# Kernel tuning notes

Hardware: AMD Instinct MI355X
Metric: run time of the kernel (lower is better)

Reference implementation:

```python
import math
import jax, jax.numpy as jnp
from jax import lax
import numpy as np

D_MODEL = 1024
BATCH = 4
SEQ = 8192
DEPTH = 2
DEC_BATCH = 8
DEC_SEQ = 32
PAST_LEN = 2048

CHUNK = 64
N_MEM = 256
Q_BLOCK = 128
EPS = 1e-6
N_EVEN = (DEPTH + 1) // 2
N_ODD = DEPTH // 2
H_A = 4
DK_A = 128
DV_A = 128
W_A = H_A * DV_A
H_B = 4
DK_B = 64
DV_B = 2 * DK_B
W_B = H_B * DV_B
H_X = 4
DH_X = 128
W_X = H_X * DH_X
W_C = D_MODEL
CONV_W = 31
ALIBI_SLOPES = tuple(2.0 ** (-8.0 * (h + 1) / H_B) for h in range(H_B))
SPLIT_EVEN = (H_A * DK_A, H_A * DK_A, W_A, W_A, W_A, H_A, H_A, 2 * H_B * DK_B, 2 * H_B * DK_B, W_B, W_B, W_X, W_X)
N_IN_EVEN = sum(SPLIT_EVEN)
SPLIT_ODD = (W_C, W_C, W_C, W_X, W_X)
N_IN_ODD = sum(SPLIT_ODD)


def lambda_init(layer):
    return 0.8 - 0.6 * math.exp(-0.3 * layer)


def rmsnorm(x, g):
    xf = x.astype(jnp.float32)
    y = xf * lax.rsqrt(jnp.mean(xf * xf, axis=-1, keepdims=True) + EPS)
    return (y * g.astype(jnp.float32)).astype(x.dtype)


def layernorm(x, g, b):
    xf = x.astype(jnp.float32)
    mu = jnp.mean(xf, axis=-1, keepdims=True)
    var = jnp.mean(jnp.square(xf - mu), axis=-1, keepdims=True)
    y = (xf - mu) * lax.rsqrt(var + EPS) * g.astype(jnp.float32) + b.astype(jnp.float32)
    return y.astype(x.dtype)


def split_cols(y, sizes):
    idx = [int(i) for i in np.cumsum(sizes)[:-1]]
    return jnp.split(y, idx, axis=-1)


def mlstm_chunk(state, inp):
    C0, n0, m0 = state
    q, k, v, ig, lf = inp
    L = q.shape[1]
    b = jnp.cumsum(lf, axis=1).transpose(0, 2, 1)
    it = ig.transpose(0, 2, 1)
    causal = jnp.tril(jnp.ones((L, L), dtype=bool))
    logw = jnp.where(causal, b[..., :, None] - b[..., None, :] + it[..., None, :], -jnp.inf)
    g = b + m0[..., None]
    m = jnp.maximum(g, jnp.max(logw, axis=-1))
    w_intra = jnp.exp(logw - m[..., None])
    w_inter = jnp.exp(g - m)
    s = jnp.einsum('blhd,bshd->bhls', q, k) * w_intra
    num = w_inter[..., None] * jnp.einsum('blhd,bhde->bhle', q, C0) + jnp.einsum('bhls,bshe->bhle', s, v)
    den = w_inter * jnp.einsum('blhd,bhd->bhl', q, n0) + jnp.sum(s, axis=-1)
    h = num / jnp.maximum(jnp.abs(den), jnp.exp(-m))[..., None]
    m_last = m[..., -1]
    decay = jnp.exp(g[..., -1] - m_last)
    w_end = jnp.exp(b[..., -1:] - b + it - m_last[..., None])
    C1 = decay[..., None, None] * C0 + jnp.einsum('bhs,bshd,bshe->bhde', w_end, k, v)
    n1 = decay[..., None] * n0 + jnp.einsum('bhs,bshd->bhd', w_end, k)
    return (C1, n1, m_last), h.transpose(0, 2, 1, 3)


def diff_attn_core(q, k, v, qpos, kpos, lam):
    s = jnp.einsum('bqhcd,bkhcd->bhcqk', q, k).astype(jnp.float32) * (DK_B ** -0.5)
    slopes = jnp.array(ALIBI_SLOPES, dtype=jnp.float32)
    dist = jnp.abs(qpos[:, None] - kpos[None, :]).astype(jnp.float32)
    s = s - slopes[:, None, None, None] * dist
    visible = (kpos // CHUNK)[None, :] <= (qpos // CHUNK)[:, None]
    s = jnp.where(visible, s, -jnp.inf)
    p = jax.nn.softmax(s, axis=-1)
    w = p[:, :, 0] - lam * p[:, :, 1]
    return jnp.einsum('bhqk,bkhd->bqhd', w.astype(v.dtype), v)


def diff_attn_prompt(q, k, v, lam):
    bsz, S = q.shape[0], q.shape[1]
    nb = S // Q_BLOCK
    qb = q.reshape(bsz, nb, Q_BLOCK, H_B, 2, DK_B).swapaxes(0, 1)
    kpos = jnp.arange(S)

    def block(args):
        qblk, j = args
        qpos = j * Q_BLOCK + jnp.arange(Q_BLOCK)
        return diff_attn_core(qblk, k, v, qpos, kpos, lam)

    o = lax.map(block, (qb, jnp.arange(nb)))
    return o.swapaxes(0, 1).reshape(bsz, S, H_B, DV_B)


def memory_kv(mem, g, w_kv, kg):
    bsz, M = mem.shape[0], mem.shape[1]
    kv = rmsnorm(mem, g) @ w_kv
    k, v = jnp.split(kv, 2, axis=-1)
    k = rmsnorm(k.reshape(bsz, M, H_X, DH_X), kg)
    return k, v.reshape(bsz, M, H_X, DH_X)


def cross_attn(q, mem_k, mem_v):
    bsz, L = q.shape[0], q.shape[1]
    s = jnp.einsum('blhd,bmhd->bhlm', q, mem_k.astype(q.dtype)).astype(jnp.float32) * (DH_X ** -0.5)
    p = jax.nn.softmax(s, axis=-1).astype(mem_v.dtype)
    return jnp.einsum('bhlm,bmhd->blhd', p, mem_v).reshape(bsz, L, W_X)


def even_layer(x, mem_k, mem_v, hist, norm_g, w_in, b_ig, b_fg, mlstm_g, qn_g, kn_g,
               lq1, lk1, lq2, lk2, subln_g, w_out, xq_g, lam_init):
    f32 = jnp.float32
    bsz, L = x.shape[0], x.shape[1]
    y = rmsnorm(x, norm_g) @ w_in
    aq, ak, av, ao, az, ai, af, bq, bk, bv, bz, xq, xz = split_cols(y, SPLIT_EVEN)
    qa = aq.reshape(bsz, L, H_A, DK_A).astype(f32)
    ka = ak.reshape(bsz, L, H_A, DK_A).astype(f32) * (DK_A ** -0.5)
    va = av.reshape(bsz, L, H_A, DV_A).astype(f32)
    ig = ai.astype(f32) + b_ig.astype(f32)
    lf = jax.nn.log_sigmoid(af.astype(f32) + b_fg.astype(f32))
    qb = rmsnorm(bq.reshape(bsz, L, H_B, 2, DK_B), qn_g)
    kb = rmsnorm(bk.reshape(bsz, L, H_B, 2, DK_B), kn_g)
    vb = bv.reshape(bsz, L, H_B, DV_B)
    lam = (jnp.exp(jnp.sum(lq1.astype(f32) * lk1.astype(f32)))
           - jnp.exp(jnp.sum(lq2.astype(f32) * lk2.astype(f32))) + lam_init)
    if hist is None:
        state0 = (jnp.zeros((bsz, H_A, DK_A, DV_A), f32), jnp.zeros((bsz, H_A, DK_A), f32),
                  jnp.zeros((bsz, H_A), f32))
        n_chunks = L // CHUNK

        def to_chunks(a):
            return a.reshape(bsz, n_chunks, CHUNK, *a.shape[2:]).swapaxes(0, 1)

        state1, ha = lax.scan(mlstm_chunk, state0, tuple(to_chunks(a) for a in (qa, ka, va, ig, lf)))
        ha = ha.swapaxes(0, 1).reshape(bsz, L, H_A, DV_A)
        ob = diff_attn_prompt(qb, kb, vb, lam)
    else:
        k_past, v_past, C0, n0, m0 = hist
        state1, ha = mlstm_chunk((C0.astype(f32), n0.astype(f32), m0.astype(f32)), (qa, ka, va, ig, lf))
        P = k_past.shape[1]
        k_all = jnp.concatenate([k_past.reshape(bsz, P, H_B, 2, DK_B).astype(kb.dtype), kb], axis=1)
        v_all = jnp.concatenate([v_past.astype(vb.dtype), vb], axis=1)
        ob = diff_attn_core(qb, k_all, v_all, P + jnp.arange(L), jnp.arange(P + L), lam)
    oa = rmsnorm(ha, mlstm_g) * jax.nn.sigmoid(ao.astype(f32)).reshape(bsz, L, H_A, DV_A)
    ob = rmsnorm(ob, subln_g) * (1.0 - lam_init)
    ox = cross_attn(rmsnorm(xq.reshape(bsz, L, H_X, DH_X), xq_g), mem_k, mem_v)
    mixed = jnp.concatenate([
        oa.reshape(bsz, L, W_A).astype(x.dtype) * jax.nn.silu(az),
        ob.reshape(bsz, L, W_B) * jax.nn.silu(bz),
        ox.astype(x.dtype) * jax.nn.silu(xz)], axis=-1)
    C1, n1, m1 = state1
    return x + mixed @ w_out, kb.reshape(bsz, L, H_B, 2 * DK_B), vb, C1, n1, m1


def odd_layer(x, mem_k, mem_v, conv_hist, norm_g, w_in, conv_w, conv_b, ln_g, ln_b, w_out, xq_g):
    bsz, L = x.shape[0], x.shape[1]
    y = rmsnorm(x, norm_g) @ w_in
    cu, cg, cz, xq, xz = split_cols(y, SPLIT_ODD)
    u = cu * jax.nn.sigmoid(cg)
    if conv_hist is None:
        u_pad = jnp.pad(u, ((0, 0), (CONV_W - 1, 0), (0, 0)))
    else:
        u_pad = jnp.concatenate([conv_hist.astype(u.dtype), u], axis=1)
    c = lax.conv_general_dilated(u_pad, conv_w.astype(u.dtype)[:, None, :], (1,), 'VALID',
                                 dimension_numbers=('NWC', 'WIO', 'NWC'),
                                 feature_group_count=W_C) + conv_b
    c = jax.nn.silu(layernorm(c, ln_g, ln_b))
    ox = cross_attn(rmsnorm(xq.reshape(bsz, L, H_X, DH_X), xq_g), mem_k, mem_v)
    mixed = jnp.concatenate([c * jax.nn.silu(cz), ox.astype(x.dtype) * jax.nn.silu(xz)], axis=-1)
    return x + mixed @ w_out, u_pad[:, -(CONV_W - 1):]


def setup_inputs(seed: int = 0) -> dict:
    key = jax.random.key(seed)
    keys = iter(jax.random.split(key, 48))

    def nrm(shape, scale):
        return jax.random.normal(next(keys), shape, jnp.float32) * scale

    def gain(shape):
        return 1.0 + nrm(shape, 0.02)

    d_in_a = W_A + W_B + W_X
    d_in_c = W_C + W_X
    return {
        'x_prompt': nrm((BATCH, SEQ, D_MODEL), 1.0),
        'x_sample': nrm((DEC_BATCH, DEC_SEQ, D_MODEL), 1.0),
        'mem_prompt': nrm((BATCH, N_MEM, D_MODEL), 1.0),
        'cache_xk': nrm((DEPTH, DEC_BATCH, N_MEM, H_X, DH_X), 1.0),
        'cache_xv': nrm((DEPTH, DEC_BATCH, N_MEM, H_X, DH_X), 1.0),
        'cache_k': nrm((N_EVEN, DEC_BATCH, PAST_LEN, H_B, 2 * DK_B), 1.0),
        'cache_v': nrm((N_EVEN, DEC_BATCH, PAST_LEN, H_B, DV_B), 1.0),
        'state_C': nrm((N_EVEN, DEC_BATCH, H_A, DK_A, DV_A), 0.5),
        'state_n': nrm((N_EVEN, DEC_BATCH, H_A, DK_A), 0.3),
        'state_m': nrm((N_EVEN, DEC_BATCH, H_A), 0.5),
        'state_conv': nrm((N_ODD, DEC_BATCH, CONV_W - 1, W_C), 0.5),
        'norm_g': gain((DEPTH, D_MODEL)),
        'w_in_a': nrm((N_EVEN, D_MODEL, N_IN_EVEN), D_MODEL ** -0.5),
        'b_ig': nrm((N_EVEN, H_A), 0.1),
        'b_fg': jnp.linspace(3.0, 6.0, H_A, dtype=jnp.float32)[None, :] + nrm((N_EVEN, H_A), 0.1),
        'mlstm_norm_g': gain((N_EVEN, H_A, DV_A)),
        'qn_g': gain((N_EVEN, DK_B)),
        'kn_g': gain((N_EVEN, DK_B)),
        'lam_q1': nrm((N_EVEN, DK_B), 0.1),
        'lam_k1': nrm((N_EVEN, DK_B), 0.1),
        'lam_q2': nrm((N_EVEN, DK_B), 0.1),
        'lam_k2': nrm((N_EVEN, DK_B), 0.1),
        'subln_g': gain((N_EVEN, DV_B)),
        'w_out_a': nrm((N_EVEN, d_in_a, D_MODEL), d_in_a ** -0.5),
        'w_in_c': nrm((N_ODD, D_MODEL, N_IN_ODD), D_MODEL ** -0.5),
        'conv_w': nrm((N_ODD, CONV_W, W_C), CONV_W ** -0.5),
        'conv_b': nrm((N_ODD, W_C), 0.02),
        'conv_ln_g': gain((N_ODD, W_C)),
# ... rest of the reference not shown
```

## Files before the change

### kernel.hip

```cpp
#include <hip/hip_runtime.h>
#include <hip/hip_cooperative_groups.h>
#include <stdint.h>
#include <stdio.h>
namespace cg = cooperative_groups;

typedef unsigned short u16;
using bf16x8 = __attribute__((ext_vector_type(8))) short;
using f32x4  = __attribute__((ext_vector_type(4))) float;
using f32x16 = __attribute__((ext_vector_type(16))) float;
using u32x4  = __attribute__((ext_vector_type(4))) unsigned;
using u32x2  = __attribute__((ext_vector_type(2))) unsigned;
#define LAS __attribute__((address_space(3)))
#define DEVI __device__ __forceinline__

constexpr int NTOKP = 32768, NTOKS = 256, NTOK = 33024;
constexpr int SEQ = 8192, LSAMP = 32, PAST = 2048, SKP = 2112;
constexpr size_t SEG = (size_t)NTOK * 512;
constexpr int NPAD_A = 5760;
constexpr float EPS = 1e-6f;
constexpr float LOG2E = 1.4426950408889634f;
constexpr size_t O_YP = 0, O_PXK = 33816576, O_PXV = 34865152, O_PK = 35913728, O_PV = 52690944,
  O_PC = 69468160, O_PN = 69730304, O_PM = 69732352, O_PCONV = 69732368, O_SK = 69855248, O_SV = 69986320,
  O_SC = 70117392, O_SN = 70641680, O_SM = 70645776, O_SCONV = 70645808;

// ... 262 lines not shown
    st_bf8(dst + (size_t)c * ldt + r0, v);
  }
}

DEVI void epi_in_a(const Params& p, LAS char* lds, int brow, int n) {
  const LAS float* Cs = (const LAS float*)lds;
  const int tid = threadIdx.x, cgp = tid & 15, c0 = cgp * 8;
  const bool samp = brow >= NTOKP;
  const int seg = n >> 2, hd = n & 3;
  if (n >= 4 && n < 12) {
    u16* base = (n < 8 ? p.KaT : p.VaT);
    const float sc = (n < 8 ? 0.08838834764831845f : 1.f);
    if (!samp) { const int b = brow >> 13, t0 = brow & 8191; store_transposed(lds, base + ((size_t)(b * 4 + hd) * 128) * SEQ + t0, SEQ, sc); }
    else {
      const int c = tid & 127, rh = (tid >> 7) * 64;
#pragma unroll
      for (int it = 0; it < 8; ++it) {
        const int r0 = rh + it * 8; const int bs = ((brow - NTOKP) + r0) >> 5, t0 = r0 & 31;
        float v[8];
#pragma unroll
        for (int j = 0; j < 8; ++j) v[j] = Cs[(r0 + j) * 132 + c] * sc;
        st_bf8(base + (size_t)NTOKP * 512 + ((size_t)(bs * 4 + hd) * 128 + c) * 32 + t0, v);
      }
    }
  }
  if (seg == 7) {
    if (!samp) { const int b = brow >> 13, t0 = brow & 8191; store_transposed(lds, p.VbT + ((size_t)(b * 4 + hd) * 128) * SEQ + t0, SEQ, 1.f); }
    else {
      const int c = tid & 127, rh = (tid >> 7) * 64;
#pragma unroll
      for (int it = 0; it < 8; ++it) {
        const int r0 = rh + it * 8; const int bs = ((brow - NTOKP) + r0) >> 5, t0 = r0 & 31;
        float v[8];
#pragma unroll
        for (int j = 0; j < 8; ++j) v[j] = Cs[(r0 + j) * 132 + c];
        st_bf8(p.VsT + ((size_t)(bs * 4 + hd) * 128 + c) * SKP + PAST + t0, v);
      }
    }
  }
  float gn[8];
  {
    const float* gp = nullptr;
    if (n >= 20 && n < 24) gp = p.in[16] + (c0 & 63);
    else if (n >= 24 && n < 28) gp = p.in[17] + (c0 & 63);
    else if (n >= 36 && n < 40) gp = p.in[32] + c0;
    else if (n == 44) gp = (cgp == 0) ? nullptr : nullptr;
#pragma unroll
    for (int j = 0; j < 8; ++j) gn[j] = gp ? gp[j] : 0.f;
    if (n == 44) {
#pragma unroll
      for (int j = 0; j < 4; ++j) { gn[j] = p.in[13][j]; gn[4 + j] = p.in[14][j]; }
    }
  }
#pragma unroll 1
  for (int it = 0; it < 8; ++it) {
    const int r = it * 16 + (tid >> 4);
    const size_t grow = (size_t)brow + r;
    float v[8];
#pragma unroll
    for (int j = 0; j < 8; ++j) v[j] = Cs[r * 132 + c0 + j];
    if (n < 4) { st_bf8(p.Qa + grow * 512 + hd * 128 + c0, v); }
    else if (n < 8) {
#pragma unroll
      for (int j = 0; j < 8; ++j) v[j] *= 0.08838834764831845f;
      st_bf8(p.Ka + grow * 512 + hd * 128 + c0, v);
    }
    else if (n < 12) {   }
    else if (n < 20) {
      if (cgp < 8) {
        float g[8];
#pragma unroll
        for (int j = 0; j < 8; ++j) g[j] = sigmoidf_(v[j]) * siluf_(Cs[r * 132 + 64 + c0 + j]);
        st_bf8(p.Ga + grow * 512 + (n - 12) * 64 + c0, g);
      }
    }
    else if (n < 28) {
      float ss = 0.f;
#pragma unroll
      for (int j = 0; j < 8; ++j) ss += v[j] * v[j];
      ss += __shfl_xor(ss, 1); ss += __shfl_xor(ss, 2); ss += __shfl_xor(ss, 4);
      const float rs = rsqrtf(ss * (1.f / 64.f) + EPS);
      const float* g = gn;
      if (n < 24) {
#pragma unroll
        for (int j = 0; j < 8; ++j) v[j] = v[j] * rs * g[j] * (0.125f * LOG2E);
        st_bf8(p.Qb + grow * 512 + hd * 128 + c0, v);
      } else {
#pragma unroll
        for (int j = 0; j < 8; ++j) v[j] = v[j] * rs * g[j];
        if (!samp) { st_f8(p.out + O_PK + grow * 512 + hd * 128 + c0, v); st_bf8(p.Kb + grow * 512 + hd * 128 + c0, v); }
        else {
          const int sr = (int)grow - NTOKP, bs = sr >> 5, t = sr & 31;
          st_f8(p.out + O_SK + (size_t)sr * 512 + hd * 128 + c0, v);
          st_bf8(p.Ks + ((size_t)(bs * SKP + PAST + t)) * 512 + hd * 128 + c0, v);
        }
      }
    }
    else if (n < 32) {
      if (!samp) st_f8(p.out + O_PV + grow * 512 + hd * 128 + c0, v);
      else st_f8(p.out + O_SV + (size_t)((int)grow - NTOKP) * 512 + hd * 128 + c0, v);
    }
    else if (n < 36) {
#pragma unroll
      for (int j = 0; j < 8; ++j) v[j] = siluf_(v[j]);
      st_bf8(p.Gb + grow * 512 + hd * 128 + c0, v);
    }
    else if (n < 40) {
      float ss = 0.f;
#pragma unroll
      for (int j = 0; j < 8; ++j) ss += v[j] * v[j];
      ss += __shfl_xor(ss, 1); ss += __shfl_xor(ss, 2); ss += __shfl_xor(ss, 4); ss += __shfl_xor(ss, 8);
      const float rs = rsqrtf(ss * (1.f / 128.f) + EPS);
      const float* g = gn;
#pragma unroll
      for (int j = 0; j < 8; ++j) v[j] = v[j] * rs * g[j] * (0.08838834764831845f * LOG2E);
      st_bf8(p.Qx + grow * 512 + hd * 128 + c0, v);
    }
    else if (n < 44) {
#pragma unroll
      for (int j = 0; j < 8; ++j) v[j] = siluf_(v[j]);
      st_bf8(p.Gx + grow * 512 + hd * 128 + c0, v);
    }
    else {
      if (cgp == 0) {
        float g[8];
#pragma unroll
        for (int j = 0; j < 4; ++j) { g[j] = v[j] + gn[j]; g[4 + j] = logsigmoidf_(v[4 + j] + gn[4 + j]); }
        st_f8(p.gates + grow * 8, g);
      }
    }
  }
}

DEVI void epi_mem(const Params& p, LAS char* lds, int l, int brow, int n) {
  const LAS float* Cs = (const LAS float*)lds;
  const int tid = threadIdx.x, cgp = tid & 15, c0 = cgp * 8;
  const int hd = n & 3;
  if (n >= 4) {
    const int b = brow >> 8, m0 = brow & 255;
    store_transposed(lds, p.XVT + ((size_t)((l * 12 + b) * 4 + hd) * 128) * 256 + m0, 256, 1.f);
  }
  float gk[8];
#pragma unroll
  for (int j = 0; j < 8; ++j) gk[j] = p.in[33][l * 128 + c0 + j];
#pragma unroll 1
  for (int it = 0; it < 8; ++it) {
    const int r = it * 16 + (tid >> 4);
    const size_t grow = (size_t)brow + r;
    float v[8];
#pragma unroll
    for (int j = 0; j < 8; ++j) v[j] = Cs[r * 132 + c0 + j];
    if (n < 4) {
      float ss = 0.f;
#pragma unroll
      for (int j = 0; j < 8; ++j) ss += v[j] * v[j];
      ss += __shfl_xor(ss, 1); ss += __shfl_xor(ss, 2); ss += __shfl_xor(ss, 4); ss += __shfl_xor(ss, 8);
      const float rs = rsqrtf(ss * (1.f / 128.f) + EPS);
      const float* g = gk;
#pragma unroll
      for (int j = 0; j < 8; ++j) v[j] = v[j] * rs * g[j];
      st_f8(p.out + O_PXK + ((size_t)l * 1024 + grow) * 512 + hd * 128 + c0, v);
      const int b = (int)grow >> 8, m = (int)grow & 255;
      st_bf8(p.XK + ((size_t)((l * 12 + b) * 256 + m)) * 512 + hd * 128 + c0, v);
    } else {
      st_f8(p.out + O_PXV + ((size_t)l * 1024 + grow) * 512 + hd * 128 + c0, v);
    }
  }
}

DEVI void load_resid(const Params& p, int layer, int brow, int n, float4 (&ra)[8], float4 (&rb)[8]) {
  const int tid = threadIdx.x, c0 = (tid & 15) * 8;
#pragma unroll
  for (int it = 0; it < 8; ++it) {
    const size_t grow = (size_t)brow + it * 16 + (tid >> 4);
    const float* res;
    if (layer == 0) res = (grow < NTOKP ? p.in[0] + grow * 1024 : p.in[1] + (grow - NTOKP) * 1024) + n * 128 + c0;
    else res = p.out + grow * 1024 + n * 128 + c0;
    ra[it] = reinterpret_cast<const float4*>(res)[0]; rb[it] = reinterpret_cast<const float4*>(res)[1];
  }
}
DEVI void epi_out(const Params& p, LAS char* lds, int layer, int brow, int n, const float4 (&ra)[8], const float4 (&rb)[8]) {
  const LAS float* Cs = (const LAS float*)lds;
  const int tid = threadIdx.x, cgp = tid & 15, c0 = cgp * 8;
#pragma unroll
  for (int q = 0; q < 8; ++q) {
    const int r = q * 16 + (tid >> 4);
    const size_t grow = (size_t)brow + r;
    float v[8];
#pragma unroll
    for (int j = 0; j < 8; ++j) v[j] = Cs[r * 132 + c0 + j];
    v[0] += ra[q].x; v[1] += ra[q].y; v[2] += ra[q].z; v[3] += ra[q].w; v[4] += rb[q].x; v[5] += rb[q].y; v[6] += rb[q].z; v[7] += rb[q].w;
    st_f8(p.out + grow * 1024 + n * 128 + c0, v);
    if (layer == 0) {
      st_bf8(p.xb + grow * 1024 + n * 128 + c0, v);
      float ss = 0.f;
#pragma unroll
      for (int j = 0; j < 8; ++j) ss += v[j] * v[j];
      ss += __shfl_xor(ss, 1); ss += __shfl_xor(ss, 2); ss += __shfl_xor(ss, 4); ss += __shfl_xor(ss, 8);
      if (cgp == 0) atomicAdd(p.ssq1 + grow, ss);
    }
  }
}

DEVI void epi_in_c(const Params& p, LAS char* lds, int brow, int n) {
  const LAS float* Cs = (const LAS float*)lds;
  const int tid = threadIdx.x, cgp = tid & 15, c0 = cgp * 8;
  u16* U = p.Qa;
  u16* Gc = p.KaT;
  float gx[8];
#pragma unroll
  for (int j = 0; j < 8; ++j) gx[j] = p.in[32][128 + c0 + j];
#pragma unroll 1
  for (int it = 0; it < 8; ++it) {
    const int r = it * 16 + (tid >> 4);
    const size_t grow = (size_t)brow + r;
    float v[8];
#pragma unroll
    for (int j = 0; j < 8; ++j) v[j] = Cs[r * 132 + c0 + j];
    if (n < 16) {
      if (cgp < 8) {
        float u[8];
#pragma unroll
        for (int j = 0; j < 8; ++j) u[j] = v[j] * sigmoidf_(Cs[r * 132 + 64 + c0 + j]);
        st_bf8(U + grow * 1024 + n * 64 + c0, u);
        if (grow < NTOKP) { const int t = (int)grow & 8191, b = (int)grow >> 13; if (t >= SEQ - 30) st_f8(p.out + O_PCONV + ((size_t)(b * 30 + t - (SEQ - 30))) * 1024 + n * 64 + c0, u); }
        else { const int sr = (int)grow - NTOKP, t = sr & 31, b = sr >> 5; if (t >= 2) st_f8(p.out + O_SCONV + ((size_t)(b * 30 + t - 2)) * 1024 + n * 64 + c0, u); }
      }
    } else if (n < 24) {
#pragma unroll
      for (int j = 0; j < 8; ++j) v[j] = siluf_(v[j]);
      st_bf8(Gc + grow * 1024 + (n - 16) * 128 + c0, v);
    } else if (n < 28) {
      float ss = 0.f;
#pragma unroll
      for (int j = 0; j < 8; ++j) ss += v[j] * v[j];
      ss += __shfl_xor(ss, 1); ss += __shfl_xor(ss, 2); ss += __shfl_xor(ss, 4); ss += __shfl_xor(ss, 8);
      const float rs = rsqrtf(ss * (1.f / 128.f) + EPS);
      const float* g = gx;
#pragma unroll
      for (int j = 0; j < 8; ++j) v[j] = v[j] * rs * g[j] * (0.08838834764831845f * LOG2E);
      st_bf8(p.Qx + grow * 512 + (n - 24) * 128 + c0, v);
    } else {
#pragma unroll
      for (int j = 0; j < 8; ++j) v[j] = siluf_(v[j]);
      st_bf8(p.Gx + grow * 512 + (n - 28) * 128 + c0, v);
    }
  }
}

DEVI void gemm_core(LAS char* lds, const u16* A0, const u16* A1, const u16* A2, int lda0, int lda1, int lda2, int segK,
                    const u16* Bt, int K, int brow, int bcol, f32x16 (&acc)[4][2]) {
  const int tid = threadIdx.x, lane = tid & 63, w = tid >> 6, wr = w >> 1, wc = w & 1, r = lane & 31, h = lane >> 5;
#pragma unroll
  for (int i = 0; i < 4; ++i)
#pragma unroll
    for (int j = 0; j < 2; ++j)
#pragma unroll
      for (int e = 0; e < 16; ++e) acc[i][j][e] = 0.f;
  const int nkt = K / 64;
  auto stage_part = [=](int kt, int buf, int part) __attribute__((always_inline)) {
    const int k0 = kt * 64;
    const int seg = k0 / segK;
    const u16* Ab = (seg == 0 ? A0 : (seg == 1 ? A1 : A2)) + (k0 - seg * segK);
    const int lda = (seg == 0 ? lda0 : (seg == 1 ? lda1 : lda2));
    LAS char* sa = lds + buf * 49152;
// ... 69 lines not shown
    for (int e = 0; e < 16; ++e) {
      const int row = 32 * (2 * (i & 1) + wr) + crow(e, h);
      const float s = scaled ? RS[128 * (i >> 1) + row] : 1.f;
#pragma unroll
      for (int jj = 0; jj < 2; ++jj) Cs[row * 132 + 32 * (2 * jj + wc) + r] = acc[i][jj][e] * s;
    }
  }
}

DEVI void gemm_tile_run(const Params& p, LAS char* lds, int which, int aux, int mt, int n, f32x16 (&acc)[4][2]) {
  const int brow = mt * 256, bcol = n * 128;
  const float* rsc = nullptr; int mode = 0;
  if (which == 0) { gemm_core(lds, p.xb, p.xb, p.xb, 1024, 1024, 1024, 1024, p.WtInA, 1024, brow, bcol, acc); rsc = p.rs0; mode = 1; }
  else if (which == 1) gemm_core(lds, p.Ga, p.Gb, p.Gx, 512, 512, 512, 512, p.WtOutA, 1536, brow, bcol, acc);
  else if (which == 2) { gemm_core(lds, p.xb, p.xb, p.xb, 1024, 1024, 1024, 1024, p.WtInC, 1024, brow, bcol, acc); rsc = p.ssq1; mode = 2; }
  else if (which == 3) gemm_core(lds, p.KaT, p.KaT + 512, p.Gx, 1024, 1024, 512, 512, p.WtOutC, 1536, brow, bcol, acc);
  else { gemm_core(lds, p.memb, p.memb, p.memb, 1024, 1024, 1024, 1024, p.WtMem + (size_t)aux * 1024 * 1024, 1024, brow, bcol, acc); rsc = p.rsmem; mode = 1; }
  lds_barrier();
  if (mode) {
    float sc = rsc[brow + threadIdx.x];
    if (mode == 2) sc = rsqrtf(sc * (1.f / 1024.f) + EPS);
    ((LAS float*)(lds + 135168))[threadIdx.x] = sc;
    lds_barrier();
  }
  if (which == 1 || which == 3) {
    float4 ra0[8], rb0[8], ra1[8], rb1[8];
    load_resid(p, which == 1 ? 0 : 1, brow, n, ra0, rb0);
    load_resid(p, which == 1 ? 0 : 1, brow + 128, n, ra1, rb1);
    stage_all(lds, acc, false);
    lds_barrier();
    epi_out(p, lds, which == 1 ? 0 : 1, brow, n, ra0, rb0);
    epi_out(p, lds + 67584, which == 1 ? 0 : 1, brow + 128, n, ra1, rb1);
    return;
  }
  stage_all(lds, acc, mode != 0);
  lds_barrier();
#pragma unroll 1
  for (int sub = 0; sub < 2; ++sub) {
    LAS char* cs = lds + sub * 67584;
    const int sr = brow + 128 * sub;
    if (which == 0) epi_in_a(p, cs, sr, n);
    else if (which == 2) epi_in_c(p, cs, sr, n);
    else epi_mem(p, cs, aux, sr, n);
  }
}

template <int which>
DEVI void phase_gemm(const Params& p, LAS char* lds) {
  constexpr int nN = (which == 0 ? 45 : (which == 2 ? 32 : 8));
  constexpr int ntiles = 128 * nN;
  const int G = gridDim.x;
  const int xcd = blockIdx.x & 7, lb = blockIdx.x >> 3, slots = G >> 3;
  f32x16 acc[4][2];
  int round = 0, t_extra = blockIdx.x;
  bool main_done = false;
  for (;;) {
    int mt, n;
    if (!main_done) {
      const int q = lb + slots * round; ++round;
      const int L = 32 * (xcd + 8 * (q >> 5)) + (q & 31);
      if (L >= ntiles) { main_done = true; continue; }
      const int mg = L / (4 * nN), rem = L - mg * 4 * nN;
      n = rem >> 2; mt = mg * 4 + (rem & 3);
    } else {
      if (t_extra >= nN) break;
      mt = 128; n = t_extra; t_extra += G;
    }
    gemm_tile_run(p, lds, which, 0, mt, n, acc);
  }
  if (which == 0) {
    for (int t = G - 1 - (int)blockIdx.x; t < 64; t += G) gemm_tile_run(p, lds, 4, t >> 5, (t >> 3) & 3, t & 7, acc);
  }
}

template <bool DIFF>
DEVI void attn_block(LAS char* lds, const u16* Q, const u16* Kg, const u16* VT, int ldv, int j0, int ntiles, int nwact,
                           int qpos0, int nkeys, float slope2, float M2, float lam, const float* subg, u16* G) {
  const int tid = threadIdx.x, lane = tid & 63, w = tid >> 6, r = lane & 31, h = lane >> 5;
  const bool act = w < nwact;
  const int qpos = qpos0 + 32 * w + r;
  const int cw = (qpos0 + 32 * w) >> 6;
  bf16x8 qf[8];
#pragma unroll
  for (int i = 0; i < 8; ++i) qf[i] = ldg8(Q + (size_t)(32 * w + r) * 512 + 16 * i + 8 * h);
  f32x16 O0[4], O1[4];
#pragma unroll
  for (int e = 0; e < 4; ++e)
#pragma unroll
    for (int i = 0; i < 16; ++i) { O0[e][i] = 0.f; O1[e][i] = 0.f; }
  float l0 = 0.f, l1 = 0.f;
  f32x16 cinit, zero16;
#pragma unroll
  for (int i = 0; i < 16; ++i) { cinit[i] = slope2 * (float)klocal(i, h); zero16[i] = 0.f; }
  const float tq = -slope2 * (float)qpos - M2;
  const int prow = pi32(r);

  auto stage = [=](int j, int buf) __attribute__((always_inline)) {
    LAS char* kb = lds + buf * 32768;
#pragma unroll
    for (int i = 0; i < 4; ++i) {
      const int pch = i * 256 + tid;
      { const int row = pch >> 4, ph = pch & 15, lg = ph ^ (row & 15);
        glds16(Kg + (size_t)(j * 64 + row) * 512 + lg * 8, kb + pch * 16); }
      { const int row = pch >> 3, ph = pch & 7, lg = ph ^ ((row >> 1) & 7);
        glds16(VT + (size_t)row * ldv + j * 64 + lg * 8, kb + 16384 + pch * 16); }
    }
  };
  __syncthreads();
  stage(j0, 0);
  asm volatile("s_waitcnt vmcnt(0)" ::: "memory");
  __syncthreads();
  for (int j = j0; j < ntiles; ++j) {
    const int buf = (j - j0) & 1;
    if (j + 1 < ntiles) stage(j + 1, buf ^ 1);
    {
      const LAS char* kb = lds + buf * 32768;
      const LAS char* vb = kb + 16384;
      const bool fast = DIFF && (j < cw);
#pragma unroll
      for (int kt = 0; kt < 2; ++kt) {
        const int krow = 32 * kt + prow;
        const LAS char* krp = kb + krow * 256;
        bf16x8 P0[2], P1[2];
        if (DIFF) {
#pragma unroll
          for (int c = 0; c < 2; ++c) {
            f32x16 s;
            if (fast) {
              s = cinit;
#pragma unroll
              for (int ks = 0; ks < 4; ++ks) {
                const int ch = (2 * (4 * c + ks) + h) ^ (krow & 15);
                s = mfma32(*reinterpret_cast<const LAS bf16x8*>(krp + ch * 16), qf[4 * c + ks], s);
              }
              const float t = tq + slope2 * (float)(j * 64 + kt * 32);
#pragma unroll
              for (int i = 0; i < 16; ++i) s[i] = __builtin_amdgcn_exp2f(s[i] + t);
            } else {
              s = zero16;
#pragma unroll
              for (int ks = 0; ks < 4; ++ks) {
                const int ch = (2 * (4 * c + ks) + h) ^ (krow & 15);
                s = mfma32(*reinterpret_cast<const LAS bf16x8*>(krp + ch * 16), qf[4 * c + ks], s);
              }
#pragma unroll
              for (int i = 0; i < 16; ++i) {
                const int kp = j * 64 + kt * 32 + klocal(i, h);
                const float bias = -slope2 * fabsf((float)(qpos - kp)) - M2;
                s[i] = (kp < nkeys && j <= cw) ? __builtin_amdgcn_exp2f(s[i] + bias) : 0.f;
              }
            }
            float ls = 0.f;
#pragma unroll
            for (int i = 0; i < 16; ++i) ls += s[i];
            if (c == 0) { l0 += ls; P0[0] = pack8(s, 0); P0[1] = pack8(s, 1); }
            else        { l1 += ls; P1[0] = pack8(s, 0); P1[1] = pack8(s, 1); }
          }
        } else {
          f32x16 s = zero16;
#pragma unroll
          for (int ks = 0; ks < 8; ++ks) {
// ... 112 lines not shown
  const float Mrow = fmaxf(m0, scan_max(a, lane));
  const float mt = b + Mrow;
  LAS float* at = (LAS float*)lds + w * 64;
  LAS float* red = (LAS float*)(lds + 1024);
  at[lane] = a;
  const int prow = pi32(r);
#pragma unroll 1
  for (int tt = 0; tt < NT; ++tt) {
    const int t = 32 * tt + r;
    const float Mrow_t = __shfl(Mrow, t), mt_t = __shfl(mt, t);
    const float winter = __expf(m0 - Mrow_t);
    bf16x8 qf[8];
    float qn = 0.f;
#pragma unroll
    for (int i = 0; i < 8; ++i) {
      qf[i] = ldg8(Qg + (size_t)t * 512 + 16 * i + 8 * h);
      const float4 na = *reinterpret_cast<const float4*>(n0 + 16 * i + 8 * h), nb = *reinterpret_cast<const float4*>(n0 + 16 * i + 8 * h + 4);
      qn += bfe(qf[i], 0) * na.x + bfe(qf[i], 1) * na.y + bfe(qf[i], 2) * na.z + bfe(qf[i], 3) * na.w
          + bfe(qf[i], 4) * nb.x + bfe(qf[i], 5) * nb.y + bfe(qf[i], 6) * nb.z + bfe(qf[i], 7) * nb.w;
    }
    qn += __shfl_xor(qn, 32);
    f32x16 H;
#pragma unroll
    for (int i = 0; i < 16; ++i) H[i] = 0.f;
#pragma unroll
    for (int ks = 0; ks < 8; ++ks) H = mfma32(ldg8(CT + (size_t)(32 * w + r) * 128 + 16 * ks + 8 * h), qf[ks], H);
#pragma unroll
    for (int i = 0; i < 16; ++i) H[i] *= winter;
    float dsum = 0.f;
    for (int st = 0; st <= tt; ++st) {
      f32x16 S;
#pragma unroll
      for (int i = 0; i < 16; ++i) S[i] = 0.f;
#pragma unroll
      for (int ks = 0; ks < 8; ++ks) S = mfma32(ldg8(Kg + (size_t)(32 * st + prow) * 512 + 16 * ks + 8 * h), qf[ks], S);
#pragma unroll
      for (int i = 0; i < 16; ++i) {
        const int s = 32 * st + klocal(i, h);
        const float wg = (s <= t) ? __expf(at[s] - Mrow_t) : 0.f;
        S[i] *= wg; dsum += S[i];
      }
#pragma unroll
      for (int sp = 0; sp < 2; ++sp)
        H = mfma32(ldg8(VT + (size_t)(32 * w + r) * ldv + 32 * st + 16 * sp + 8 * h), pack8(S, sp), H);
    }
    dsum += __shfl_xor(dsum, 32);
    const float den = winter * qn + dsum;
    const float inv = 1.f / fmaxf(fabsf(den), __expf(-mt_t));
    float ss = 0.f;
#pragma unroll
    for (int i = 0; i < 16; ++i) { H[i] *= inv; ss += H[i] * H[i]; }
    ss += __shfl_xor(ss, 32);
    if (h == 0) red[w * 64 + t] = ss;
    __syncthreads();
    const float tot = red[t] + red[64 + t] + red[128 + t] + red[192 + t];
    const float rs = rsqrtf(tot * (1.f / 128.f) + EPS);
    u16* grow = G + (size_t)t * 512;
    u32x2 gt[4]; float4 mv[4];
#pragma unroll
    for (int g = 0; g < 4; ++g) {
      const int e0 = 32 * w + 8 * g + 4 * h;
      gt[g] = *reinterpret_cast<const u32x2*>(grow + e0);
      mv[g] = *reinterpret_cast<const float4*>(mg + e0);
    }
#pragma unroll
    for (int g = 0; g < 4; ++g) {
      const int e0 = 32 * w + 8 * g + 4 * h;
      u32x2 o = {cvtpk(H[4 * g + 0] * rs * mv[g].x * bflo(gt[g][0]), H[4 * g + 1] * rs * mv[g].y * bfhi(gt[g][0])),
                 cvtpk(H[4 * g + 2] * rs * mv[g].z * bflo(gt[g][1]), H[4 * g + 3] * rs * mv[g].w * bfhi(gt[g][1]))};
      *reinterpret_cast<u32x2*>(grow + e0) = o;
    }
    __syncthreads();
  }
}

DEVI void m1_item(const Params& p, LAS char* lds, int item) {
  const int tid = threadIdx.x, lane = tid & 63, w = tid >> 6, r = lane & 31, h = lane >> 5;
  const int bh = item >> 7, c = item & 127, b = bh >> 2, hd = bh & 3;
  const size_t row0 = (size_t)b * SEQ + c * 64;
  f32x16 acc[4]; float nh, bL, amax;
  __syncthreads();
  mlstm_local<2>(lds, p.gates + row0 * 8, hd, p.KaT + (size_t)bh * 128 * SEQ + c * 64, p.VaT + (size_t)bh * 128 * SEQ + c * 64, SEQ, acc, nh, bL, amax);
  u16* Chat = p.xb + ((size_t)item * 128) * 128;
#pragma unroll
  for (int et = 0; et < 4; ++et)
#pragma unroll
    for (int g = 0; g < 4; ++g) {
      const int d0 = 32 * w + 8 * g + 4 * h, e = 32 * et + r;
      u32x2 o = {cvtpk(acc[et][4 * g], acc[et][4 * g + 1]), cvtpk(acc[et][4 * g + 2], acc[et][4 * g + 3])};
      *reinterpret_cast<u32x2*>(Chat + (size_t)e * 128 + d0) = o;
    }
  if (h == 0) p.nhat[(size_t)item * 128 + 32 * w + r] = nh;
  if (tid == 0) { p.tabA[item] = bL; p.tabB[item] = bL + amax; }
}

DEVI void phase_scan(const Params& p, LAS char* lds) {
  const int tid = threadIdx.x, lane = tid & 63;
  LAS float* al = (LAS float*)lds; LAS float* be = al + 128; LAS float* ms = al + 256;
  for (int u = blockIdx.x; u < 16 * 32; u += gridDim.x) {
    const int bh = u >> 5, part = u & 31;
    __syncthreads();
    if (tid < 64) {
      const float A0 = p.tabA[bh * 128 + 2 * lane], A1 = p.tabA[bh * 128 + 2 * lane + 1];
      const float B0 = p.tabB[bh * 128 + 2 * lane], B1 = p.tabB[bh * 128 + 2 * lane + 1];
      const float SAi = scan_add(A0 + A1, lane);
      const float SA0 = SAi - A1, SA1 = SAi;
      const float D0 = B0 - SA0, D1 = B1 - SA1;
      const float PMi = scan_max(fmaxf(D0, D1), lane);
      float PMx = __shfl_up(PMi, 1); if (lane == 0) PMx = -INFINITY;
      const float mn0 = SA0 + fmaxf(0.f, fmaxf(PMx, D0));
      const float mn1 = SA1 + fmaxf(0.f, PMi);
      float mprev = __shfl_up(mn1, 1); if (lane == 0) mprev = 0.f;
      al[2 * lane] = __expf(A0 + mprev - mn0); be[2 * lane] = __expf(B0 - mn0);
      al[2 * lane + 1] = __expf(A1 + mn0 - mn1); be[2 * lane + 1] = __expf(B1 - mn1);
      ms[2 * lane] = mprev; ms[2 * lane + 1] = mn0;
      if (lane == 63) ms[128] = mn1;
    }
    __syncthreads();
    if (part == 0) {
      if (tid < 129) p.mtab[bh * 129 + tid] = ms[tid];
      if (tid == 0) p.out[O_PM + bh] = ms[128];
    }
    u16* base = p.xb + (size_t)bh * 128 * 16384 + part * 512 + tid * 2;
    float c0 = 0.f, c1 = 0.f;
    for (int c = 0; c < 128; c += 8) {
      unsigned v[8];
#pragma unroll
      for (int j = 0; j < 8; ++j) v[j] = *reinterpret_cast<const unsigned*>(base + (size_t)(c + j) * 16384);
#pragma unroll
      for (int j = 0; j < 8; ++j) {
        *reinterpret_cast<unsigned*>(base + (size_t)(c + j) * 16384) = cvtpk(c0, c1);
        const float a_ = al[c + j], b_ = be[c + j];
        c0 = a_ * c0 + b_ * bflo(v[j]); c1 = a_ * c1 + b_ * bfhi(v[j]);
      }
    }
    { const int idx = part * 512 + tid * 2, e = idx >> 7, d = idx & 127;
      p.out[O_PC + ((size_t)bh * 128 + d) * 128 + e] = c0;
      p.out[O_PC + ((size_t)bh * 128 + d + 1) * 128 + e] = c1; }
    if (part == 0 && tid < 128) {
      float n = 0.f;
      for (int c = 0; c < 128; c += 16) {
        float nv[16];
#pragma unroll
        for (int j = 0; j < 16; ++j) nv[j] = p.nhat[((size_t)bh * 128 + c + j) * 128 + tid];
#pragma unroll
        for (int j = 0; j < 16; ++j) {
          p.nstate[((size_t)bh * 128 + c + j) * 128 + tid] = n;
          n = al[c + j] * n + be[c + j] * nv[j];
        }
      }
      p.out[O_PN + bh * 128 + tid] = n;
    }
  }
}

DEVI void m3_item(const Params& p, LAS char* lds, int item) {
  const int bh = item >> 7, c = item & 127, b = bh >> 2, hd = bh & 3;
  const size_t row0 = (size_t)b * SEQ + c * 64;
  __syncthreads();
  mlstm_out<2>(lds, p.gates + row0 * 8, hd, p.Qa + row0 * 512 + hd * 128, p.Ka + row0 * 512 + hd * 128,
               p.VaT + (size_t)bh * 128 * SEQ + c * 64, SEQ, p.xb + (size_t)item * 16384, p.nstate + (size_t)item * 128,
               p.mtab[bh * 129 + c], p.in[15] + hd * 128, p.Ga + row0 * 512 + hd * 128);
}

DEVI void ms_item(const Params& p, LAS char* lds, int bh) {
  const int tid = threadIdx.x, lane = tid & 63, w = tid >> 6, r = lane & 31, h = lane >> 5;
  const int b = bh >> 2, hd = bh & 3;
  const size_t row0 = (size_t)NTOKP + b * 32;
  const float m0 = p.in[9][bh];
  const float* n0 = p.in[8] + bh * 128;
  const u16* KTs = p.KaT + (size_t)NTOKP * 512 + (size_t)bh * 128 * 32;
  const u16* VTs = p.VaT + (size_t)NTOKP * 512 + (size_t)bh * 128 * 32;
  __syncthreads();
  mlstm_out<1>(lds, p.gates + row0 * 8, hd, p.Qa + row0 * 512 + hd * 128, p.Ka + row0 * 512 + hd * 128, VTs, 32,
               p.C0sT + (size_t)bh * 16384, n0, m0, p.in[15] + hd * 128, p.Ga + row0 * 512 + hd * 128);
  f32x16 acc[4]; float nh, bL, amax;
  mlstm_local<1>(lds, p.gates + row0 * 8, hd, KTs, VTs, 32, acc, nh, bL, amax);
  const float mlast = bL + fmaxf(m0, amax);
  const float decay = __expf(bL + m0 - mlast), beta = __expf(bL + amax - mlast);
#pragma unroll
  for (int et = 0; et < 4; ++et)
#pragma unroll
    for (int i = 0; i < 16; ++i) {
      const int d = 32 * w + crow(i, h), e = 32 * et + r;
      const size_t o = ((size_t)bh * 128 + d) * 128 + e;
      p.out[O_SC + o] = decay * p.in[7][o] + beta * acc[et][i];
    }
  if (h == 0) { const int d = 32 * w + r; p.out[O_SN + bh * 128 + d] = decay * n0[d] + beta * nh; }
  if (tid == 0) p.out[O_SM + bh] = mlast;
}

DEVI void phase_conv(const Params& p, LAS char* lds) {
  const int tid = threadIdx.x, lane = tid & 63, w = tid >> 6;
  const u16* U = p.Qa; u16* Gc = p.KaT;
  LAS u16* win = (LAS u16*)lds;
  LAS float* cs = (LAS float*)(lds + 40960);
  LAS float* st = (LAS float*)(lds + 40960 + 32768);
  float cw[4][31], cb[4], lg[4], lb[4];
#pragma unroll
  for (int c = 0; c < 4; ++c) {
    const int chn = c * 256 + tid;
#pragma unroll
    for (int j = 0; j < 31; ++j) cw[c][j] = p.in[25][j * 1024 + chn];
    cb[c] = p.in[26][chn]; lg[c] = p.in[27][chn]; lb[c] = p.in[28][chn];
  }
  const int ntile = NTOK / 8;
  auto fetch = [=](int tile, int cgp, u32x4 (&rg)[5]) __attribute__((always_inline)) {
    const int row0 = tile * 8;
    const bool samp = row0 >= NTOKP;
    const int t0 = samp ? ((row0 - NTOKP) & 31) : (row0 & 8191);
    const int bs = samp ? ((row0 - NTOKP) >> 5) : 0;
    const int seqbase = row0 - t0;
#pragma unroll
    for (int q = 0; q < 5; ++q) {
      const int pch = tid + 256 * q, rr = pch >> 5, ch = pch & 31, t = t0 - 30 + rr;
      u32x4 v = {0, 0, 0, 0};
      if (pch < 38 * 32) {
        if (t >= 0) v = *reinterpret_cast<const u32x4*>(U + (size_t)(seqbase + t) * 1024 + cgp * 256 + ch * 8);
        else if (samp) {
          const float4* sc = reinterpret_cast<const float4*>(p.in[10] + ((size_t)(bs * 30 + 30 + t)) * 1024 + cgp * 256 + ch * 8);
          const float4 a = sc[0], c = sc[1];
          v = u32x4{cvtpk(a.x, a.y), cvtpk(a.z, a.w), cvtpk(c.x, c.y), cvtpk(c.z, c.w)};
        }
      }
      rg[q] = v;
    }
  };
  auto commit = [=](int buf, const u32x4 (&rg)[5]) __attribute__((always_inline)) {
#pragma unroll
    for (int q = 0; q < 5; ++q) {
      const int pch = tid + 256 * q;
      if (pch < 38 * 32) *reinterpret_cast<LAS u32x4*>(win + buf * (38 * 256) + (pch >> 5) * 256 + (pch & 31) * 8) = rg[q];
    }
  };
  int tile = blockIdx.x;
  if (tile >= ntile) return;
  u32x4 rg[5];
  __syncthreads();
  fetch(tile, 0, rg);
  commit(0, rg);
  __syncthreads();
  for (; tile < ntile; tile += gridDim.x) {
    const int row0 = tile * 8;
    const int ntl = tile + gridDim.x;
#pragma unroll
    for (int cgp = 0; cgp < 4; ++cgp) {
      const bool more = (cgp < 3) || (ntl < ntile);
      if (more) fetch(cgp < 3 ? tile : ntl, cgp < 3 ? cgp + 1 : 0, rg);
      const LAS u16* wb = win + (cgp & 1) * (38 * 256);
      float wv[38];
#pragma unroll
      for (int rr = 0; rr < 38; ++rr) wv[rr] = bf2f(wb[rr * 256 + tid]);
#pragma unroll
      for (int i = 0; i < 8; ++i) {
        float a = cb[cgp];
#pragma unroll
        for (int j = 0; j < 31; ++j) a += cw[cgp][j] * wv[i + j];
        cs[i * 1024 + cgp * 256 + tid] = a;
      }
      if (more) commit((cgp + 1) & 1, rg);
      __syncthreads();
    }
    u16 gv[4][8];
#pragma unroll
    for (int c = 0; c < 4; ++c)
#pragma unroll
      for (int i = 0; i < 8; ++i) gv[c][i] = Gc[(size_t)(row0 + i) * 1024 + c * 256 + tid];
#pragma unroll
    for (int q = 0; q < 2; ++q) {
      const int i = 2 * w + q;
      float a1 = 0.f, a2 = 0.f;
#pragma unroll
      for (int k = 0; k < 16; ++k) { const float v = cs[i * 1024 + lane + 64 * k]; a1 += v; a2 += v * v; }
      a1 = wsum(a1); a2 = wsum(a2);
      if (lane == 0) {
        const float mu = a1 * (1.f / 1024.f);
        const float var = fmaxf(a2 * (1.f / 1024.f) - mu * mu, 0.f);
        st[2 * i] = mu; st[2 * i + 1] = rsqrtf(var + EPS);
      }
    }
    __syncthreads();
#pragma unroll
    for (int c = 0; c < 4; ++c) {
      const int chn = c * 256 + tid;
#pragma unroll
      for (int i = 0; i < 8; ++i) {
        const float y = (cs[i * 1024 + chn] - st[2 * i]) * st[2 * i + 1] * lg[c] + lb[c];
        Gc[(size_t)(row0 + i) * 1024 + chn] = f2bf(siluf_(y) * bf2f(gv[c][i]));
      }
    }
    __syncthreads();
  }
}

struct AttnConst { float M2d, M2x, lam; };
DEVI AttnConst attn_consts(const Params& p, int layer) {
  const int lane = threadIdx.x & 63;
  AttnConst c;
  const float gq = max_abs64(p.in[16], 64, lane), gk = max_abs64(p.in[17], 64, lane);
  float kd = 0.f, kx = 0.f;
  for (int i = lane; i < (int)gridDim.x * 4; i += 64) { kd = fmaxf(kd, p.kmaxp[i]); kx = fmaxf(kx, p.kmaxp[1024 * (1 + layer) + i]); }
  kd = wmax(kd); kx = wmax(kx);
  c.M2d = (8.f * gq * 0.125f * LOG2E) * fmaxf(8.f * gk, sqrtf(kd)) * 1.01f;
  const float xq = max_abs64(p.in[32] + layer * 128, 128, lane), xk = max_abs64(p.in[33] + layer * 128, 128, lane);
  c.M2x = (11.313708f * xq * 0.08838834764831845f * LOG2E) * fmaxf(11.313708f * xk, sqrtf(kx)) * 1.01f;
  float d1 = p.in[18][lane] * p.in[19][lane], d2 = p.in[20][lane] * p.in[21][lane];
  d1 = wsum(d1); d2 = wsum(d2);
  c.lam = __expf(d1) - __expf(d2) + 0.2f;
  return c;
}

DEVI void cross_item(const Params& p, LAS char* lds, int layer, int it, float M2x) {
  const int hd = it & 3;
  size_t row0; int mb, nw;
  if (it < 1024) { const int rb = it >> 2; row0 = (size_t)rb * 128; mb = rb >> 6; nw = 4; }
  else { const int bs = (it - 1024) >> 2; row0 = (size_t)NTOKP + bs * 32; mb = 4 + bs; nw = 1; }
  attn_block<false>(lds, p.Qx + row0 * 512 + hd * 128, p.XK + ((size_t)(layer * 12 + mb) * 256) * 512 + hd * 128,
                    p.XVT + ((size_t)((layer * 12 + mb) * 4 + hd) * 128) * 256, 256, 0, 4, nw, 0, 256, 0.f, M2x, 0.f, nullptr,
                    p.Gx + row0 * 512 + hd * 128);
}

DEVI void diff_item(const Params& p, LAS char* lds, int it, float M2d, float lam) {
  const bool pr = it < 1024;
  const int hd = pr ? 3 - (it >> 8) : (it - 1024) & 3;
  const int qb = pr ? 63 - ((it >> 2) & 63) : 0;
  const int b = pr ? (it & 3) : (it - 1024) >> 2;
  const int bh = b * 4 + hd;
  const size_t row0 = pr ? (size_t)b * SEQ + qb * 128 : (size_t)NTOKP + b * 32;
  const float slope2 = exp2f(-2.f * (hd + 1)) * LOG2E;
  const u16* Kp = pr ? p.Kb + (size_t)b * SEQ * 512 + hd * 128 : p.Ks + (size_t)b * SKP * 512 + hd * 128;
  const u16* Vp = pr ? p.VbT + (size_t)bh * 128 * SEQ : p.VsT + (size_t)bh * 128 * SKP;
  const int qpos0 = pr ? qb * 128 : PAST;
  const float kcut = (float)qpos0 - (2.f * M2d + 64.f) / slope2;
  int j0 = (int)floorf((kcut - 63.f) * (1.f / 64.f));
  j0 = max(j0, 0);
  attn_block<true>(lds, p.Qb + row0 * 512 + hd * 128, Kp, Vp, pr ? SEQ : SKP, j0, pr ? 2 * qb + 2 : 33, pr ? 4 : 1,
                   qpos0, pr ? SEQ : PAST + 32, slope2, M2d, lam, p.in[22], p.Gb + row0 * 512 + hd * 128);
}

DEVI int snake(int k, int g, int G) { return (k & 1) ? (k * G + (G - 1 - g)) : (k * G + g); }

constexpr int NPHASE = 9;
DEVI void run_phase(const Params& p, LAS char* lds, int ph) {
  const int G = gridDim.x, g = blockIdx.x;
  switch (ph) {
    case 0: phase_prep(p); break;
    case 1: phase_gemm<0>(p, lds); break;
    case 2: {
      const AttnConst c = attn_consts(p, 0);
      for (int it = g; it < 1056; it += G) cross_item(p, lds, 0, it, c.M2x);
      for (int it = g; it < 2048; it += G) m1_item(p, lds, it);
    } break;
    case 3: {
      const AttnConst c = attn_consts(p, 0);
      (void)c;
      phase_scan(p, lds);
    } break;
    case 4: {
      const AttnConst c = attn_consts(p, 0);
      unsigned* qhead = reinterpret_cast<unsigned*>(p.kmaxp + 3 * 1024) + 16;
      volatile LAS int* slot = (volatile LAS int*)(lds + LDS_BYTES - 16);
      for (;;) {
        __syncthreads();
        if (threadIdx.x == 0) *slot = (int)__hip_atomic_fetch_add(qhead, 1u, __ATOMIC_RELAXED, __HIP_MEMORY_SCOPE_AGENT);
        __syncthreads();
        const int it = *slot;
        if (it >= 1056) break;
        diff_item(p, lds, it, c.M2d, c.lam);
      }
      for (;;) {
        __syncthreads();
        if (threadIdx.x == 0) *slot = (int)__hip_atomic_fetch_add(qhead + 16, 1u, __ATOMIC_RELAXED, __HIP_MEMORY_SCOPE_AGENT);
        __syncthreads();
        const int it = *slot;
        if (it >= 2048) break;
        m3_item(p, lds, it);
      }
      for (int it = G - 1 - g; it < 32; it += G) ms_item(p, lds, it);
    } break;
    case 5: phase_gemm<1>(p, lds); break;
    case 6: phase_gemm<2>(p, lds); break;
    case 7: {
      const AttnConst c = attn_consts(p, 1);
      phase_conv(p, lds);
      for (int it = g; it < 1056; it += G) cross_item(p, lds, 1, it, c.M2x);
    } break;
    case 8: phase_gemm<3>(p, lds); break;
  }
}

DEVI void grid_bar(unsigned* ctr, unsigned& epoch) {
  asm volatile("s_waitcnt vmcnt(0)" ::: "memory");
  __syncthreads();
  if (threadIdx.x == 0) {
    __builtin_amdgcn_fence(__ATOMIC_RELEASE, "agent");
    asm volatile("s_waitcnt vmcnt(0)" ::: "memory");
    __hip_atomic_fetch_add(ctr, 1u, __ATOMIC_RELAXED, __HIP_MEMORY_SCOPE_AGENT);
    epoch += 1u;
    const unsigned target = epoch * gridDim.x;
    while (__hip_atomic_load(ctr, __ATOMIC_RELAXED, __HIP_MEMORY_SCOPE_AGENT) < target) __builtin_amdgcn_s_sleep(1);
    __builtin_amdgcn_fence(__ATOMIC_ACQUIRE, "agent");
    asm volatile("s_waitcnt vmcnt(0)" ::: "memory");
  }
  __syncthreads();
}

__global__ void __launch_bounds__(256, 1) mega(Params p, int ph_lo, int ph_hi) {
  extern __shared__ __attribute__((aligned(16))) char smem[];
  LAS char* lds = (LAS char*)smem;
  cg::grid_group grid = cg::this_grid();
  unsigned epoch = 0;
  unsigned* ctr = reinterpret_cast<unsigned*>(p.kmaxp + 3 * 1024);
#define RUNPH(k) if (ph_lo <= (k) && (k) < ph_hi) { if ((k) > ph_lo) { if ((k) == 1) grid.sync(); else grid_bar(ctr, epoch); } run_phase(p, lds, (k)); }
  RUNPH(0) RUNPH(1) RUNPH(2) RUNPH(3) RUNPH(4) RUNPH(5) RUNPH(6) RUNPH(7) RUNPH(8)
#undef RUNPH
}

#ifndef MULTI_LAUNCH
#define MULTI_LAUNCH 0
#endif

extern "C" void kernel_launch(void* const* d_in, const int* in_sizes, int n_in, void* d_out, int out_size, void* d_ws, size_t ws_size,
                              hipStream_t stream) {
  static int grid_blocks = 0;
  if (!grid_blocks) {
    int dev = 0, cus = 0, per_cu = 0;
// ... 54 lines not shown
```

Measured before the change: 2.852 ms.

## Use LDS-only barriers, unroll epilogue loops, rebalance tail GEMM tiles across XCDs

Replaces many __syncthreads calls in attention, mLSTM, conv and work-queue loops with an LDS-only barrier, so the block no longer waits on outstanding global memory operations at each sync. Partially unrolls the three GEMM epilogue row loops. When the first GEMM phase runs with a grid of 256, the leftover tail tiles and memory-projection tiles are spread across blocks on the upper four XCDs instead of indexing by block id. The weaker barriers are only correct if no global store needs to be visible across waves at those points.

```diff
diff --git a/kernel.hip b/kernel.hip
--- a/kernel.hip
+++ b/kernel.hip
@@ -338,7 +338,7 @@
       for (int j = 0; j < 4; ++j) { gn[j] = p.in[13][j]; gn[4 + j] = p.in[14][j]; }
     }
   }
-#pragma unroll 1
+#pragma unroll 4
   for (int it = 0; it < 8; ++it) {
     const int r = it * 16 + (tid >> 4);
     const size_t grow = (size_t)brow + r;
@@ -429,7 +429,7 @@
   float gk[8];
 #pragma unroll
   for (int j = 0; j < 8; ++j) gk[j] = p.in[33][l * 128 + c0 + j];
-#pragma unroll 1
+#pragma unroll 4
   for (int it = 0; it < 8; ++it) {
     const int r = it * 16 + (tid >> 4);
     const size_t grow = (size_t)brow + r;
@@ -496,7 +496,7 @@
   float gx[8];
 #pragma unroll
   for (int j = 0; j < 8; ++j) gx[j] = p.in[32][128 + c0 + j];
-#pragma unroll 1
+#pragma unroll 4
   for (int it = 0; it < 8; ++it) {
     const int r = it * 16 + (tid >> 4);
     const size_t grow = (size_t)brow + r;
@@ -672,7 +672,12 @@
   const int G = gridDim.x;
   const int xcd = blockIdx.x & 7, lb = blockIdx.x >> 3, slots = G >> 3;
   f32x16 acc[4][2];
-  int round = 0, t_extra = blockIdx.x;
+  int round = 0, t_extra = blockIdx.x, t_mem = G - 1 - (int)blockIdx.x;
+  if (which == 0 && G == 256) {
+    const int idx = (xcd >= 4) ? lb * 4 + (xcd - 4) : 1 << 20;
+    t_extra = idx < 45 ? idx : 1 << 20;
+    t_mem = (idx >= 45 && idx < 109) ? idx - 45 : 1 << 20;
+  }
   bool main_done = false;
   for (;;) {
     int mt, n;
@@ -689,7 +694,7 @@
     gemm_tile_run(p, lds, which, 0, mt, n, acc);
   }
   if (which == 0) {
-    for (int t = G - 1 - (int)blockIdx.x; t < 64; t += G) gemm_tile_run(p, lds, 4, t >> 5, (t >> 3) & 3, t & 7, acc);
+    for (int t = t_mem; t < 64; t += G) gemm_tile_run(p, lds, 4, t >> 5, (t >> 3) & 3, t & 7, acc);
   }
 }
 
@@ -726,7 +731,7 @@
         glds16(VT + (size_t)row * ldv + j * 64 + lg * 8, kb + 16384 + pch * 16); }
     }
   };
-  __syncthreads();
+  lds_barrier();
   stage(j0, 0);
   asm volatile("s_waitcnt vmcnt(0)" ::: "memory");
   __syncthreads();
@@ -945,7 +950,7 @@
     for (int i = 0; i < 16; ++i) { H[i] *= inv; ss += H[i] * H[i]; }
     ss += __shfl_xor(ss, 32);
     if (h == 0) red[w * 64 + t] = ss;
-    __syncthreads();
+    lds_barrier();
     const float tot = red[t] + red[64 + t] + red[128 + t] + red[192 + t];
     const float rs = rsqrtf(tot * (1.f / 128.f) + EPS);
     u16* grow = G + (size_t)t * 512;
@@ -963,7 +968,7 @@
                  cvtpk(H[4 * g + 2] * rs * mv[g].z * bflo(gt[g][1]), H[4 * g + 3] * rs * mv[g].w * bfhi(gt[g][1]))};
       *reinterpret_cast<u32x2*>(grow + e0) = o;
     }
-    __syncthreads();
+    lds_barrier();
   }
 }
 
@@ -972,7 +977,7 @@
   const int bh = item >> 7, c = item & 127, b = bh >> 2, hd = bh & 3;
   const size_t row0 = (size_t)b * SEQ + c * 64;
   f32x16 acc[4]; float nh, bL, amax;
-  __syncthreads();
+  lds_barrier();
   mlstm_local<2>(lds, p.gates + row0 * 8, hd, p.KaT + (size_t)bh * 128 * SEQ + c * 64, p.VaT + (size_t)bh * 128 * SEQ + c * 64, SEQ, acc, nh, bL, amax);
   u16* Chat = p.xb + ((size_t)item * 128) * 128;
 #pragma unroll
@@ -1050,7 +1055,7 @@
 DEVI void m3_item(const Params& p, LAS char* lds, int item) {
   const int bh = item >> 7, c = item & 127, b = bh >> 2, hd = bh & 3;
   const size_t row0 = (size_t)b * SEQ + c * 64;
-  __syncthreads();
+  lds_barrier();
   mlstm_out<2>(lds, p.gates + row0 * 8, hd, p.Qa + row0 * 512 + hd * 128, p.Ka + row0 * 512 + hd * 128,
                p.VaT + (size_t)bh * 128 * SEQ + c * 64, SEQ, p.xb + (size_t)item * 16384, p.nstate + (size_t)item * 128,
                p.mtab[bh * 129 + c], p.in[15] + hd * 128, p.Ga + row0 * 512 + hd * 128);
@@ -1064,7 +1069,7 @@
   const float* n0 = p.in[8] + bh * 128;
   const u16* KTs = p.KaT + (size_t)NTOKP * 512 + (size_t)bh * 128 * 32;
   const u16* VTs = p.VaT + (size_t)NTOKP * 512 + (size_t)bh * 128 * 32;
-  __syncthreads();
+  lds_barrier();
   mlstm_out<1>(lds, p.gates + row0 * 8, hd, p.Qa + row0 * 512 + hd * 128, p.Ka + row0 * 512 + hd * 128, VTs, 32,
                p.C0sT + (size_t)bh * 16384, n0, m0, p.in[15] + hd * 128, p.Ga + row0 * 512 + hd * 128);
   f32x16 acc[4]; float nh, bL, amax;
@@ -1152,7 +1157,7 @@
         cs[i * 1024 + cgp * 256 + tid] = a;
       }
       if (more) commit((cgp + 1) & 1, rg);
-      __syncthreads();
+      lds_barrier();
     }
     u16 gv[4][8];
 #pragma unroll
@@ -1172,7 +1177,7 @@
         st[2 * i] = mu; st[2 * i + 1] = rsqrtf(var + EPS);
       }
     }
-    __syncthreads();
+    lds_barrier();
 #pragma unroll
     for (int c = 0; c < 4; ++c) {
       const int chn = c * 256 + tid;
@@ -1182,7 +1187,7 @@
         Gc[(size_t)(row0 + i) * 1024 + chn] = f2bf(siluf_(y) * bf2f(gv[c][i]));
       }
     }
-    __syncthreads();
+    lds_barrier();
   }
 }
 
@@ -1254,17 +1259,17 @@
       unsigned* qhead = reinterpret_cast<unsigned*>(p.kmaxp + 3 * 1024) + 16;
       volatile LAS int* slot = (volatile LAS int*)(lds + LDS_BYTES - 16);
       for (;;) {
-        __syncthreads();
+        lds_barrier();
         if (threadIdx.x == 0) *slot = (int)__hip_atomic_fetch_add(qhead, 1u, __ATOMIC_RELAXED, __HIP_MEMORY_SCOPE_AGENT);
-        __syncthreads();
+        lds_barrier();
         const int it = *slot;
         if (it >= 1056) break;
         diff_item(p, lds, it, c.M2d, c.lam);
       }
       for (;;) {
-        __syncthreads();
+        lds_barrier();
         if (threadIdx.x == 0) *slot = (int)__hip_atomic_fetch_add(qhead + 16, 1u, __ATOMIC_RELAXED, __HIP_MEMORY_SCOPE_AGENT);
-        __syncthreads();
+        lds_barrier();
         const int it = *slot;
         if (it >= 2048) break;
         m3_item(p, lds, it);
```

Result: no change. 2.842 ms (-0.3%).
